# Kernel tuning notes

Measured on AMD Instinct MI355X. Metric: run time of the kernel, lower is better.

## Reference

```python
import functools
import jax, jax.numpy as jnp
from jax import lax

D_MODEL = 2048
BATCH = 4
SEQ = 4096
DEPTH = 1
DEC_BATCH = 128
DEC_SEQ = 8
PAST_LEN = 16384

ATTN_HEADS = 16
ATTN_KV_HEADS = 4
ATTN_HEAD_DIM = 64
ATTN_GROUP = ATTN_HEADS // ATTN_KV_HEADS
WINDOW = 128
ATTN_WIDTH = ATTN_HEADS * ATTN_HEAD_DIM
KV_WIDTH = ATTN_KV_HEADS * ATTN_HEAD_DIM
HGRN_HEADS = 8
HGRN_DK = 128
HGRN_DV = 128
HGRN_KW = HGRN_HEADS * HGRN_DK
HGRN_VW = HGRN_HEADS * HGRN_DV
HGRN_CHUNK = 64
MIX_WIDTH = ATTN_WIDTH + HGRN_VW
IN_PROJ_WIDTH = ATTN_WIDTH + 2 * KV_WIDTH + 2 * HGRN_KW + 2 * HGRN_VW
IN_PROJ_SPLITS = (ATTN_WIDTH,
                  ATTN_WIDTH + KV_WIDTH,
                  ATTN_WIDTH + 2 * KV_WIDTH,
                  ATTN_WIDTH + 2 * KV_WIDTH + HGRN_KW,
                  ATTN_WIDTH + 2 * KV_WIDTH + 2 * HGRN_KW,
                  ATTN_WIDTH + 2 * KV_WIDTH + 2 * HGRN_KW + HGRN_VW)
MEM_TOKENS = 256
MEM_HEADS = 4
MEM_HEAD_DIM = 128
MEM_WIDTH = MEM_HEADS * MEM_HEAD_DIM
D_FF = 5632
FFN_RESIDUAL = 0.5
EPS = 1e-6


def rmsnorm(x, g):
    xf = x.astype(jnp.float32)
    y = xf * lax.rsqrt(jnp.mean(xf * xf, axis=-1, keepdims=True) + EPS)
    return (y * g.astype(jnp.float32)).astype(x.dtype)


def half_ffn(x, g_pre, g_post, w_gate, w_up, w_down):
    h = rmsnorm(x, g_pre)
    f = (jax.nn.silu(h @ w_gate) * (h @ w_up)) @ w_down
    return x + FFN_RESIDUAL * rmsnorm(f, g_post)


def alibi_slopes():
    return 2.0 ** (-8.0 * jnp.arange(1, ATTN_HEADS + 1, dtype=jnp.float32) / ATTN_HEADS)


def sink_attention(q, k, v, qpos, kpos, sinks):
    s = jnp.einsum('bnqhgd,bnkhd->bnhgqk', q, k).astype(jnp.float32) * (ATTN_HEAD_DIM ** -0.5)
    dist = qpos[:, :, None] - kpos[:, None, :]
    valid = (kpos[:, None, :] >= 0) & (dist >= 0) & (dist < WINDOW)
    slopes = alibi_slopes().reshape(ATTN_KV_HEADS, ATTN_GROUP)[:, :, None, None]
    s = s - slopes * dist[None, :, None, None].astype(jnp.float32)
    s = jnp.where(valid[None, :, None, None], s, -jnp.inf)
    sink = sinks.astype(jnp.float32).reshape(ATTN_KV_HEADS, ATTN_GROUP)[:, :, None, None]
    m = jnp.maximum(jnp.max(s, axis=-1, keepdims=True), sink)
    p = jnp.exp(s - m)
    p = p / (jnp.sum(p, axis=-1, keepdims=True) + jnp.exp(sink - m))
    return jnp.einsum('bnhgqk,bnkhd->bnqhgd', p.astype(v.dtype), v)


def window_attention_prompt(q, k, v, sinks):
    B, S = q.shape[:2]
    nb = S // WINDOW
    qb = q.reshape(B, nb, WINDOW, ATTN_KV_HEADS, ATTN_GROUP, ATTN_HEAD_DIM)
    kb = k.reshape(B, nb, WINDOW, ATTN_KV_HEADS, ATTN_HEAD_DIM)
    vb = v.reshape(B, nb, WINDOW, ATTN_KV_HEADS, ATTN_HEAD_DIM)

    def band(a):
        prev = jnp.concatenate([jnp.zeros_like(a[:, :1]), a[:, :-1]], axis=1)
        return jnp.concatenate([prev, a], axis=2)

    start = jnp.arange(nb)[:, None] * WINDOW
    qpos = start + jnp.arange(WINDOW)[None, :]
    kpos = start - WINDOW + jnp.arange(2 * WINDOW)[None, :]
    o = sink_attention(qb, band(kb), band(vb), qpos, kpos, sinks)
    return o.reshape(B, S, ATTN_WIDTH), k[:, -WINDOW:], v[:, -WINDOW:]


def window_attention_sample(q, k, v, sinks, cache_k, cache_v):
    B, T = q.shape[:2]
    kk = jnp.concatenate([cache_k, k], axis=1)
    vv = jnp.concatenate([cache_v, v], axis=1)
    qpos = (PAST_LEN + jnp.arange(T))[None, :]
    kpos = (PAST_LEN - WINDOW + jnp.arange(WINDOW + T))[None, :]
    o = sink_attention(q[:, None], kk[:, None], vv[:, None], qpos, kpos, sinks)
    return o.reshape(B, T, ATTN_WIDTH), kk[:, -WINDOW:], vv[:, -WINDOW:]


def hgrn2_features(q_raw, f_raw, i_raw, lower_bound):
    B, T = q_raw.shape[:2]
    shp = (B, T, HGRN_HEADS, HGRN_DK)
    fr = f_raw.astype(jnp.float32).reshape(shp)
    lb = lower_bound.reshape(HGRN_HEADS, HGRN_DK)
    logf = jnp.log(lb + (1.0 - lb) * jax.nn.sigmoid(fr))
    k = (1.0 - lb) * jax.nn.sigmoid(-fr)
    q = jax.nn.silu(q_raw.astype(jnp.float32)).reshape(shp)
    v = i_raw.astype(jnp.float32).reshape(B, T, HGRN_HEADS, HGRN_DV)
    return q, k, v, logf


def hgrn2_chunked(q, k, v, logf, S0, chunk):
    B, T = q.shape[:2]
    n = T // chunk

    def to_chunks(a):
        return jnp.moveaxis(a.reshape(B, n, chunk, *a.shape[2:]), 1, 0)

    causal = jnp.tril(jnp.ones((chunk, chunk), dtype=bool))[None, :, :, None, None]

    def step(S, inp):
        qc, kc, vc, lc = inp
        L = jnp.cumsum(lc, axis=1)
        diff = L[:, :, None] - L[:, None, :]
        decay = jnp.exp(jnp.where(causal, diff, -jnp.inf))
        A = jnp.einsum('bthk,btshk,bshk->bhts', qc, decay, kc)
        o = jnp.einsum('bhts,bshv->bthv', A, vc) + jnp.einsum('bthk,bhkv->bthv', qc * jnp.exp(L), S)
        L_end = L[:, -1]
        S_new = jnp.exp(L_end)[..., None] * S + jnp.einsum(
            'bshk,bshv->bhkv', kc * jnp.exp(L_end[:, None] - L), vc)
        return S_new, o

    S_fin, o = lax.scan(step, S0.astype(jnp.float32),
                        (to_chunks(q), to_chunks(k), to_chunks(v), to_chunks(logf)))
    o = jnp.moveaxis(o, 0, 1).reshape(B, T, HGRN_HEADS, HGRN_DV)
    return o, S_fin


def memory_kv(mem, g, w_k, w_v):
    B = mem.shape[0]
    m = rmsnorm(mem, g)
    k = (m @ w_k).reshape(B, -1, MEM_HEADS, MEM_HEAD_DIM)
    v = (m @ w_v).reshape(B, -1, MEM_HEADS, MEM_HEAD_DIM)
    return k, v


def memory_attention(h, mem_k, mem_v, w_q, w_o):
    B, T = h.shape[:2]
    q = (h @ w_q).reshape(B, T, MEM_HEADS, MEM_HEAD_DIM)
    s = jnp.einsum('bthd,bmhd->bhtm', q, mem_k).astype(jnp.float32) * (MEM_HEAD_DIM ** -0.5)
    p = jax.nn.softmax(s, axis=-1).astype(mem_v.dtype)
    o = jnp.einsum('bhtm,bmhd->bthd', p, mem_v).reshape(B, T, MEM_WIDTH)
    return o @ w_o


def trunk_layer(x, mem_k, mem_v, window_mixer, recurrent_mixer, p):
    x = half_ffn(x, p['ffn1_norm_pre'], p['ffn1_norm_post'], p['ffn1_w_gate'], p['ffn1_w_up'], p['ffn1_w_down'])
    B, T = x.shape[:2]
    h = rmsnorm(x, p['mix_norm_pre'])
    q_a, k_a, v_a, q_h, f_h, i_h, g_h = jnp.split(h @ p['w_in'], IN_PROJ_SPLITS, axis=-1)
    q_a = q_a.reshape(B, T, ATTN_KV_HEADS, ATTN_GROUP, ATTN_HEAD_DIM)
    k_a = k_a.reshape(B, T, ATTN_KV_HEADS, ATTN_HEAD_DIM)
    v_a = v_a.reshape(B, T, ATTN_KV_HEADS, ATTN_HEAD_DIM)
    o_a, win_k, win_v = window_mixer(q_a, k_a, v_a, p['attn_sinks'])
    hq, hk, hv, hlogf = hgrn2_features(q_h, f_h, i_h, p['lower_bound'])
    o_h, S = recurrent_mixer(hq, hk, hv, hlogf)
    a = rmsnorm(o_a, p['attn_out_gain'])
    r = rmsnorm(o_h.astype(x.dtype), p['hgrn_out_gain']).reshape(B, T, HGRN_VW) * jax.nn.silu(g_h)
    mixed = jnp.concatenate([a, r], axis=-1) @ p['w_out']
    x = x + rmsnorm(mixed, p['mix_norm_post'])
    h = rmsnorm(x, p['mem_norm_pre'])
    x = x + rmsnorm(memory_attention(h, mem_k, mem_v, p['w_mem_q'], p['w_mem_o']), p['mem_norm_post'])
    x = half_ffn(x, p['ffn2_norm_pre'], p['ffn2_norm_post'], p['ffn2_w_gate'], p['ffn2_w_up'], p['ffn2_w_down'])
    return x, win_k, win_v, S


def setup_inputs(seed: int = 0) -> dict:
    key = jax.random.key(seed)
    keys = iter(jax.random.split(key, 40))

    def nrm(shape, scale):
        return scale * jax.random.normal(next(keys), shape, jnp.float32)

    def gain(width):
        return 1.0 + 0.01 * nrm((DEPTH, width), 1.0)

    return {
        'x_prompt': nrm((BATCH, SEQ, D_MODEL), 1.0),
        'x_sample': nrm((DEC_BATCH, DEC_SEQ, D_MODEL), 1.0),
        'mem_prompt': nrm((BATCH, MEM_TOKENS, D_MODEL), 1.0),
        'cache_win_k': nrm((DEPTH, DEC_BATCH, WINDOW, ATTN_KV_HEADS, ATTN_HEAD_DIM), 1.0),
        'cache_win_v': nrm((DEPTH, DEC_BATCH, WINDOW, ATTN_KV_HEADS, ATTN_HEAD_DIM), 1.0),
        'state_hgrn': nrm((DEPTH, DEC_BATCH, HGRN_HEADS, HGRN_DK, HGRN_DV), 0.5),
        'cache_mem_k': nrm((DEPTH, DEC_BATCH, MEM_TOKENS, MEM_HEADS, MEM_HEAD_DIM), 1.0),
        'cache_mem_v': nrm((DEPTH, DEC_BATCH, MEM_TOKENS, MEM_HEADS, MEM_HEAD_DIM), 1.0),
        'ffn1_norm_pre': gain(D_MODEL),
        'ffn1_norm_post': gain(D_MODEL),
        'ffn1_w_gate': nrm((DEPTH, D_MODEL, D_FF), D_MODEL ** -0.5),
        'ffn1_w_up': nrm((DEPTH, D_MODEL, D_FF), D_MODEL ** -0.5),
        'ffn1_w_down': nrm((DEPTH, D_FF, D_MODEL), D_FF ** -0.5),
        'mix_norm_pre': gain(D_MODEL),
        'mix_norm_post': gain(D_MODEL),
        'w_in': nrm((DEPTH, D_MODEL, IN_PROJ_WIDTH), D_MODEL ** -0.5),
        'attn_sinks': nrm((DEPTH, ATTN_HEADS), 1.0),
        'hgrn_lb_logits': nrm((DEPTH + 1, HGRN_KW), 0.5),
        'attn_out_gain': gain(ATTN_WIDTH),
        'hgrn_out_gain': gain(HGRN_DV),
        'w_out': nrm((DEPTH, MIX_WIDTH, D_MODEL), MIX_WIDTH ** -0.5),
        'mem_norm_pre': gain(D_MODEL),
        'mem_norm_post': gain(D_MODEL),
        'mem_norm_kv': gain(D_MODEL),
        'w_mem_q': nrm((DEPTH, D_MODEL, MEM_WIDTH), D_MODEL ** -0.5),
        'w_mem_k': nrm((DEPTH, D_MODEL, MEM_WIDTH), D_MODEL ** -0.5),
        'w_mem_v': nrm((DEPTH, D_MODEL, MEM_WIDTH), D_MODEL ** -0.5),
        'w_mem_o': nrm((DEPTH, MEM_WIDTH, D_MODEL), MEM_WIDTH ** -0.5),
        'ffn2_norm_pre': gain(D_MODEL),
        'ffn2_norm_post': gain(D_MODEL),
        'ffn2_w_gate': nrm((DEPTH, D_MODEL, D_FF), D_MODEL ** -0.5),
        'ffn2_w_up': nrm((DEPTH, D_MODEL, D_FF), D_MODEL ** -0.5),
        'ffn2_w_down': nrm((DEPTH, D_FF, D_MODEL), D_FF ** -0.5),
    }


def reference(x_prompt, x_sample, mem_prompt, cache_win_k, cache_win_v, state_hgrn, cache_mem_k, cache_mem_v,
              ffn1_norm_pre, ffn1_norm_post, ffn1_w_gate, ffn1_w_up, ffn1_w_down,
              mix_norm_pre, mix_norm_post, w_in, attn_sinks, hgrn_lb_logits, attn_out_gain, hgrn_out_gain, w_out,
              mem_norm_pre, mem_norm_post, mem_norm_kv, w_mem_q, w_mem_k, w_mem_v, w_mem_o,
              ffn2_norm_pre, ffn2_norm_post, ffn2_w_gate, ffn2_w_up, ffn2_w_down):
    lower_bounds = jnp.cumsum(jax.nn.softmax(hgrn_lb_logits.astype(jnp.float32), axis=0), axis=0)
    y_p = x_prompt
    y_s = x_sample
# ... rest of the reference not shown
```

## Files before the change

kernel.hip:

```cpp
#include <hip/hip_runtime.h>
#include <hip/hip_cooperative_groups.h>
#include <cstdio>
#include <cstdint>
namespace cg = cooperative_groups;

#define LAS __attribute__((address_space(3)))
typedef unsigned short bf16;
typedef short bf16x8 __attribute__((ext_vector_type(8)));
typedef short s16x4 __attribute__((ext_vector_type(4)));
typedef float f32x4 __attribute__((ext_vector_type(4)));
typedef float f32x2 __attribute__((ext_vector_type(2)));
typedef unsigned u32x4 __attribute__((ext_vector_type(4)));
typedef unsigned u32x2 __attribute__((ext_vector_type(2)));
typedef __bf16 bf16x2_t __attribute__((ext_vector_type(2)));

constexpr int DM = 2048, DFF = 5632, NIN = 5632;
constexpr int MP = 16384, MS = 1024, MT = MP + MS;
constexpr int SEQ = 4096, PAST = 16384;
constexpr int ZQA = 0, ZKA = 1024, ZVA = 1280, ZHQ = 1536, ZHF = 2560, ZHI = 3584, ZHG = 4608;
constexpr float EPS = 1e-6f;
constexpr size_t O_Y = 0, O_PWK = 35651584, O_PWV = 35782656, O_PH = 35913728, O_PMK = 36438016, O_PMV = 36962304,
                 O_SWK = 37486592, O_SWV = 41680896, O_SH = 45875200;
constexpr size_t MiB = 1048576;
constexpr size_t WS_WGU = 0, WS_WD = 44 * MiB, WS_WIN = 66 * MiB, WS_WOUT = 88 * MiB, WS_WMQ = 96 * MiB, WS_WMKV = 98 * MiB, WS_WMO = 102 * MiB,
// ... 559 lines not shown
                const float sg = sigmoidf_(fraw); cum[cc] += __logf(lb[cc] + omlb[cc] * sg); L[cc][i] = cum[cc]; kk[cc][i] = omlb[cc] * (1.0f - sg); qq[cc][i] = siluf_(qraw); }
        LAS float* tot = (LAS float*)(lds + TOT);
        *(LAS f32x2*)(tot + tq8 * 128 + c0) = (f32x2){cum[0], cum[1]};
        LDS_BARRIER();
        float pre[2] = {0.f, 0.f}, Lmid[2] = {0.f, 0.f}, Lend[2] = {0.f, 0.f};
#pragma unroll
        for (int g = 0; g < 8; ++g) { const f32x2 tv = *(const LAS f32x2*)(tot + g * 128 + c0);
#pragma unroll
            for (int cc = 0; cc < 2; ++cc) { pre[cc] += (g < tq8) ? tv[cc] : 0.f; Lmid[cc] += (g < 4) ? tv[cc] : 0.f; Lend[cc] += tv[cc]; } }
        unsigned kh[2][4], vp[2][4];
#pragma unroll
        for (int i = 0; i < 8; ++i) { const int t = tq8 * 8 + i; float qt[2], kt[2], qlv[2], qhv[2]; unsigned short khv[2];
#pragma unroll
            for (int cc = 0; cc < 2; ++cc) { const float Lt = pre[cc] + L[cc][i];
                qt[cc] = qq[cc][i] * __expf(fminf(Lt - Lmid[cc], 80.f)); kt[cc] = kk[cc][i] * __expf(fminf(Lmid[cc] - Lt, 80.f));
                qlv[cc] = qq[cc][i] * __expf(Lt); qhv[cc] = qq[cc][i] * __expf(Lbase[cc] + Lt); khv[cc] = f2bf(kk[cc][i] * __expf(Lend[cc] - Lt)); }
            *(LAS unsigned*)(lds + QT + t * 272 + c0 * 2) = pk2(qt[0], qt[1]); *(LAS unsigned*)(lds + KT + t * 272 + c0 * 2) = pk2(kt[0], kt[1]);
            *(LAS unsigned*)(lds + QL + t * 272 + c0 * 2) = pk2(qlv[0], qlv[1]);
            *(unsigned*)(QH + (r0 + t) * 1024 + h * 128 + c0) = pk2(qhv[0], qhv[1]);
            const unsigned v0 = R.v[i] & 0xffffu, v1 = R.v[i] >> 16;
            if (i & 1) { kh[0][i >> 1] |= (unsigned)khv[0] << 16; kh[1][i >> 1] |= (unsigned)khv[1] << 16; vp[0][i >> 1] |= v0 << 16; vp[1][i >> 1] |= v1 << 16; }
            else { kh[0][i >> 1] = khv[0]; kh[1][i >> 1] = khv[1]; vp[0][i >> 1] = v0; vp[1][i >> 1] = v1; } }
#pragma unroll
        for (int cc = 0; cc < 2; ++cc) { *(LAS u32x4*)(lds + KH + (c0 + cc) * 144 + tq8 * 16) = (u32x4){kh[cc][0], kh[cc][1], kh[cc][2], kh[cc][3]};
            *(LAS u32x4*)(lds + VT + (c0 + cc) * 144 + tq8 * 16) = (u32x4){vp[cc][0], vp[cc][1], vp[cc][2], vp[cc][3]}; }
        if (tq8 == 0) *(LAS f32x2*)(lds + DCL + c0 * 4) = (f32x2){__expf(Lend[0]), __expf(Lend[1])};
        Lbase[0] += Lend[0]; Lbase[1] += Lend[1];
    }
    LDS_BARRIER();
    {
        const int ti = wave >> 1;
#pragma unroll
        for (int q = 0; q < 2; ++q) { const int si = (wave & 1) * 2 + q; f32x4 a = (f32x4){0.f, 0.f, 0.f, 0.f};
#pragma unroll
            for (int ks = 0; ks < 4; ++ks) { const bf16x8 af = *(const LAS bf16x8*)(lds + QT + (ti * 16 + fr) * 272 + (ks * 32 + fq * 8) * 2), bfv = *(const LAS bf16x8*)(lds + KT + (si * 16 + fr) * 272 + (ks * 32 + fq * 8) * 2);
                a = MFMA16(af, bfv, a); }
#pragma unroll
            for (int jj = 0; jj < 4; ++jj) { const int t = ti * 16 + fq * 4 + jj, s = si * 16 + fr; const float v = (s <= t) ? a[jj] : 0.f; *(LAS unsigned short*)(lds + AM + t * 144 + s * 2) = f2bf(v); } }
    }
    LDS_BARRIER();
    {
        const int ti = wave >> 1; bf16x8 bm[2], ql[4];
#pragma unroll
        for (int kk = 0; kk < 2; ++kk) bm[kk] = *(const LAS bf16x8*)(lds + AM + (ti * 16 + fr) * 144 + (kk * 32 + fq * 8) * 2);
#pragma unroll
        for (int ks = 0; ks < 4; ++ks) ql[ks] = *(const LAS bf16x8*)(lds + QL + (ti * 16 + fr) * 272 + (ks * 32 + fq * 8) * 2);
#pragma unroll
        for (int q = 0; q < 4; ++q) { const int dvt = (wave & 1) * 4 + q; f32x4 o = (f32x4){0.f, 0.f, 0.f, 0.f};
#pragma unroll
            for (int kk = 0; kk < 2; ++kk) { const bf16x8 af = *(const LAS bf16x8*)(lds + VT + (dvt * 16 + fr) * 144 + (kk * 32 + fq * 8) * 2); o = MFMA16(af, bm[kk], o); }
            if (j > 0) {
#pragma unroll
                for (int ks = 0; ks < 4; ++ks) { const bf16x8 sf = *(const LAS bf16x8*)(lds + UCT + (dvt * 16 + fr) * 272 + (ks * 32 + fq * 8) * 2); o = MFMA16(sf, ql[ks], o); } }
            *(u32x2*)(OI + (r0 + ti * 16 + fr) * 1024 + h * 128 + dvt * 16 + fq * 4) = (u32x2){pk2(o[0], o[1]), pk2(o[2], o[3])}; }
        bf16x8 ka[2];
#pragma unroll
        for (int kk = 0; kk < 2; ++kk) ka[kk] = *(const LAS bf16x8*)(lds + KH + (wave * 16 + fr) * 144 + (kk * 32 + fq * 8) * 2);
        const f32x4 dvec = *(const LAS f32x4*)(lds + DCL + (wave * 16 + fq * 4) * 4);
#pragma unroll
        for (int dvt = 0; dvt < 8; ++dvt) { f32x4 uu = uc[dvt] * dvec;
#pragma unroll
            for (int kk = 0; kk < 2; ++kk) { const bf16x8 bv = *(const LAS bf16x8*)(lds + VT + (dvt * 16 + fr) * 144 + (kk * 32 + fq * 8) * 2); uu = MFMA16(ka[kk], bv, uu); }
            uc[dvt] = uu; }
    }
    LDS_BARRIER();
#pragma unroll
    for (int dvt = 0; dvt < 8; ++dvt) *(LAS u32x2*)(lds + UCT + (dvt * 16 + fr) * 272 + (wave * 16 + fq * 4) * 2) = (u32x2){pk2(uc[dvt][0], uc[dvt][1]), pk2(uc[dvt][2], uc[dvt][3])};
}
__device__ __forceinline__ void hgrn_passB(const bf16* UT, const float* DC, bf16* ST, float* PH, int gtid, int gthreads) {
    for (int e = gtid; e < 32 * 4096; e += gthreads) { const int seq = e >> 12, rem = e & 4095, dv = rem >> 5, dk = (rem & 31) * 4;
        u32x2 uw[16]; f32x4 Dv[16];
#pragma unroll
        for (int c = 0; c < 16; ++c) { const size_t u = (size_t)seq * 16 + c; uw[c] = *(const u32x2*)(UT + u * 16384 + dv * 128 + dk); Dv[c] = *(const f32x4*)(DC + u * 128 + dk); }
        f32x4 S = (f32x4){0.f, 0.f, 0.f, 0.f};
#pragma unroll
        for (int c = 0; c < 16; ++c) { const size_t u = (size_t)seq * 16 + c;
            const f32x4 U = (f32x4){bflo(uw[c].x), bfhi(uw[c].x), bflo(uw[c].y), bfhi(uw[c].y)};
            u32x2 w; w.x = pk2(S[0], S[1]); w.y = pk2(S[2], S[3]); *(u32x2*)(ST + u * 16384 + dv * 128 + dk) = w;
            S = Dv[c] * S + U; }
#pragma unroll
        for (int j = 0; j < 4; ++j) PH[(size_t)seq * 16384 + (dk + j) * 128 + dv] = S[j];
    }
}
struct PassCRaw { u32x4 q[4]; u32x2 o[4]; u32x4 s[16]; };
__device__ __forceinline__ void hgrn_passC_load(PassCRaw& R, int u, const bf16* QH, const bf16* OI, const bf16* ST, int wave, int lane) {
    const int c = u & 63, h = (u >> 6) & 7, b = u >> 9; const int fr = lane & 15, fq = lane >> 4; const size_t row = (size_t)b * SEQ + c * 64 + (wave >> 1) * 16 + fr;
#pragma unroll
    for (int ks = 0; ks < 4; ++ks) R.q[ks] = ld8_bf16(QH + row * 1024 + h * 128 + ks * 32 + fq * 8);
#pragma unroll
    for (int q = 0; q < 4; ++q) R.o[q] = *(const u32x2*)(OI + row * 1024 + h * 128 + ((wave & 1) * 4 + q) * 16 + fq * 4);
#pragma unroll
    for (int q = 0; q < 4; ++q)
#pragma unroll
        for (int ks = 0; ks < 4; ++ks) R.s[q * 4 + ks] = ld8_bf16(ST + (size_t)(u >> 2) * 16384 + (((wave & 1) * 4 + q) * 16 + fr) * 128 + ks * 32 + fq * 8);
}
__device__ __forceinline__ void hgrn_passC_unit(int u, const PassCRaw& R, bf16* HB, int wave, int lane) {
    const int c = u & 63, h = (u >> 6) & 7, b = u >> 9; const int fr = lane & 15, fq = lane >> 4; const size_t r0 = (size_t)b * SEQ + c * 64;
    const int ti = wave >> 1; const size_t row = r0 + ti * 16 + fr;
#pragma unroll
    for (int q = 0; q < 4; ++q) { const int dvt = (wave & 1) * 4 + q;
        f32x4 o = (f32x4){bflo(R.o[q].x), bfhi(R.o[q].x), bflo(R.o[q].y), bfhi(R.o[q].y)};
#pragma unroll
        for (int ks = 0; ks < 4; ++ks) o = MFMA16(__builtin_bit_cast(bf16x8, R.s[q * 4 + ks]), __builtin_bit_cast(bf16x8, R.q[ks]), o);
        u32x2 w; w.x = pk2(o[0], o[1]); w.y = pk2(o[2], o[3]); *(u32x2*)(HB + row * DM + 1024 + h * 128 + dvt * 16 + fq * 4) = w; }
}
__device__ __forceinline__ void hgrn_sample_unit(int unit, const bf16* Z, const float* lbl, const float* S0, float* S1, bf16* HB, LAS unsigned char* lds, int tid) {
    LAS float* Fl = (LAS float*)lds; LAS float* Kk = Fl + 1024; LAS float* Qq = Fl + 2048; LAS float* Vv = Fl + 3072; LAS float* red = Fl + 4096;
    const int h = unit & 7, b = unit >> 3; const size_t r0 = (size_t)MP + b * 8;
    const int dv4 = tid & 31, dkg = tid >> 5; const size_t sb = (size_t)unit * 16384;
    f32x4 S[8], op[8];
#pragma unroll
    for (int i = 0; i < 8; ++i) S[i] = *(const f32x4*)(S0 + sb + (dkg * 8 + i) * 128 + dv4 * 4);
    if (tid < 128) { const int ch = tid; const float l0 = lbl[h * 128 + ch], l1 = lbl[1024 + h * 128 + ch]; const float lb = 1.0f / (1.0f + __expf(l1 - l0)), omlb = 1.0f - lb;
#pragma unroll
        for (int t = 0; t < 8; ++t) { const bf16* zr = Z + (r0 + t) * NIN + h * 128 + ch; const float fraw = bf2f(zr[ZHF]), qraw = bf2f(zr[ZHQ]); const float sg = sigmoidf_(fraw);
            Fl[t * 128 + ch] = lb + omlb * sg; Kk[t * 128 + ch] = omlb * (1.0f - sg); Qq[t * 128 + ch] = siluf_(qraw); } }
    else if (tid < 256) { const int ch = tid - 128;
#pragma unroll
        for (int t = 0; t < 8; ++t) Vv[t * 128 + ch] = bf2f(Z[(r0 + t) * NIN + ZHI + h * 128 + ch]); }
    LDS_BARRIER();
#pragma unroll
    for (int t = 0; t < 8; ++t) { const f32x4 v = *(const LAS f32x4*)(Vv + t * 128 + dv4 * 4); f32x4 acc = (f32x4){0.f, 0.f, 0.f, 0.f};
#pragma unroll
        for (int i = 0; i < 8; ++i) { const int dk = dkg * 8 + i; const float f = Fl[t * 128 + dk], k = Kk[t * 128 + dk], q = Qq[t * 128 + dk]; S[i] = S[i] * f + v * k; acc = acc + S[i] * q; }
        op[t] = acc; }
#pragma unroll
    for (int i = 0; i < 8; ++i) *(f32x4*)(S1 + sb + (dkg * 8 + i) * 128 + dv4 * 4) = S[i];
#pragma unroll
    for (int t = 0; t < 8; ++t) *(LAS f32x4*)(red + (dkg * 8 + t) * 128 + dv4 * 4) = op[t];
    LDS_BARRIER();
    for (int o = tid; o < 1024; o += 512) { const int t = o >> 7, dv = o & 127; float s = 0.f;
#pragma unroll
        for (int g = 0; g < 16; ++g) s += red[(g * 8 + t) * 128 + dv];
        HB[(r0 + t) * DM + 1024 + h * 128 + dv] = f2bf(s); }
    LDS_BARRIER();
}
__device__ __forceinline__ void mix_norm_rows(bf16* HB, const bf16* Z, const float* ga, const float* gh, int gw, int NGW, int lane) {
    float gav[16], ghv[16];
#pragma unroll
    for (int i = 0; i < 8; ++i) { gav[i] = ga[lane * 8 + i]; gav[8 + i] = ga[512 + lane * 8 + i]; }
#pragma unroll
    for (int i = 0; i < 16; ++i) ghv[i] = gh[(lane & 7) * 16 + i];
    int row = gw;
    u32x4 c[6], n[6];
#pragma unroll
    for (int i = 0; i < 6; ++i) { c[i] = (u32x4){0u, 0u, 0u, 0u}; n[i] = c[i]; }
    if (row < MT) { const bf16* hr = HB + (size_t)row * DM; const bf16* zr = Z + (size_t)row * NIN + ZHG + lane * 16;
        c[0] = *(const u32x4*)(hr + lane * 8); c[1] = *(const u32x4*)(hr + 512 + lane * 8); c[2] = *(const u32x4*)(hr + 1024 + lane * 16); c[3] = *(const u32x4*)(hr + 1024 + lane * 16 + 8);
        c[4] = *(const u32x4*)zr; c[5] = *(const u32x4*)(zr + 8); }
    while (row < MT) {
        const int nrow = row + NGW;
        if (nrow < MT) { const bf16* hr = HB + (size_t)nrow * DM; const bf16* zr = Z + (size_t)nrow * NIN + ZHG + lane * 16;
            n[0] = *(const u32x4*)(hr + lane * 8); n[1] = *(const u32x4*)(hr + 512 + lane * 8); n[2] = *(const u32x4*)(hr + 1024 + lane * 16); n[3] = *(const u32x4*)(hr + 1024 + lane * 16 + 8);
            n[4] = *(const u32x4*)zr; n[5] = *(const u32x4*)(zr + 8); }
        bf16* hr = HB + (size_t)row * DM;
        {   float v[16];
#pragma unroll
            for (int i = 0; i < 4; ++i) { v[2 * i] = bflo(c[0][i]); v[2 * i + 1] = bfhi(c[0][i]); v[8 + 2 * i] = bflo(c[1][i]); v[8 + 2 * i + 1] = bfhi(c[1][i]); }
            float ss = 0.f;
#pragma unroll
            for (int i = 0; i < 16; ++i) ss += v[i] * v[i];
            const float rstd = rsqrtf(wave_sum(ss) * (1.0f / 1024.0f) + EPS);
#pragma unroll
            for (int i = 0; i < 16; ++i) v[i] *= rstd * gav[i];
            *(u32x4*)(hr + lane * 8) = (u32x4){pk2(v[0], v[1]), pk2(v[2], v[3]), pk2(v[4], v[5]), pk2(v[6], v[7])};
            *(u32x4*)(hr + 512 + lane * 8) = (u32x4){pk2(v[8], v[9]), pk2(v[10], v[11]), pk2(v[12], v[13]), pk2(v[14], v[15])}; }
        {   float v[16], g[16];
#pragma unroll
            for (int i = 0; i < 4; ++i) { v[2 * i] = bflo(c[2][i]); v[2 * i + 1] = bfhi(c[2][i]); v[8 + 2 * i] = bflo(c[3][i]); v[8 + 2 * i + 1] = bfhi(c[3][i]);
                g[2 * i] = bflo(c[4][i]); g[2 * i + 1] = bfhi(c[4][i]); g[8 + 2 * i] = bflo(c[5][i]); g[8 + 2 * i + 1] = bfhi(c[5][i]); }
            float ss = 0.f;
#pragma unroll
            for (int i = 0; i < 16; ++i) ss += v[i] * v[i];
            ss += __shfl_xor(ss, 1); ss += __shfl_xor(ss, 2); ss += __shfl_xor(ss, 4);
            const float rstd = rsqrtf(ss * (1.0f / 128.0f) + EPS);
#pragma unroll
            for (int i = 0; i < 16; ++i) v[i] = v[i] * rstd * ghv[i] * siluf_(g[i]);
            *(u32x4*)(hr + 1024 + lane * 16) = (u32x4){pk2(v[0], v[1]), pk2(v[2], v[3]), pk2(v[4], v[5]), pk2(v[6], v[7])};
            *(u32x4*)(hr + 1024 + lane * 16 + 8) = (u32x4){pk2(v[8], v[9]), pk2(v[10], v[11]), pk2(v[12], v[13]), pk2(v[14], v[15])}; }
#pragma unroll
        for (int i = 0; i < 6; ++i) c[i] = n[i];
        row = nrow;
    }
}
__device__ __forceinline__ void win_outputs(const bf16* Z, const float* cK, const float* cV, float* out, int gtid, int gthreads) {
    for (int e = gtid; e < 2 * 4 * 128 * 64; e += gthreads) { const int which = e >> 15, r = e & 32767, c4 = (r & 63) * 4, t = (r >> 6) & 127, b = r >> 13;
        const bf16* z = Z + (size_t)(b * SEQ + SEQ - 128 + t) * NIN + (which ? ZVA : ZKA) + c4; const u32x2 w = *(const u32x2*)z;
        *(f32x4*)(out + (which ? O_PWV : O_PWK) + ((size_t)(b * 128 + t) * 256 + c4)) = (f32x4){bflo(w.x), bfhi(w.x), bflo(w.y), bfhi(w.y)}; }
    for (int e = gtid; e < 2 * 128 * 8 * 64; e += gthreads) { const int which = e >> 16, r = e & 65535, c4 = (r & 63) * 4, t = (r >> 6) & 7, b = r >> 9;
        const bf16* z = Z + (size_t)(MP + b * 8 + t) * NIN + (which ? ZVA : ZKA) + c4; const u32x2 w = *(const u32x2*)z;
        *(f32x4*)(out + (which ? O_SWV : O_SWK) + ((size_t)(b * 128 + 120 + t) * 256 + c4)) = (f32x4){bflo(w.x), bfhi(w.x), bflo(w.y), bfhi(w.y)}; }
}
__device__ __forceinline__ void win_cache_copy(const float* cK, const float* cV, float* out, int gtid, int gthreads) {
    constexpr int BLK = 120 * 64, TOT = 2 * 128 * BLK;
    for (int e0 = gtid; e0 < TOT; e0 += 8 * gthreads) { f32x4 v[8];
#pragma unroll
        for (int k = 0; k < 8; ++k) { const int e = e0 + k * gthreads; if (e < TOT) { const int wb = e / BLK, i = e - wb * BLK, which = wb >> 7, b = wb & 127; v[k] = *(const f32x4*)((which ? cV : cK) + (size_t)(b * 128 + 8) * 256 + (size_t)i * 4); } }
#pragma unroll
        for (int k = 0; k < 8; ++k) { const int e = e0 + k * gthreads; if (e < TOT) { const int wb = e / BLK, i = e - wb * BLK, which = wb >> 7, b = wb & 127; *(f32x4*)(out + (which ? O_SWV : O_SWK) + (size_t)(b * 128) * 256 + (size_t)i * 4) = v[k]; } } }
}

#define RLX_AGENT __ATOMIC_RELAXED, __HIP_MEMORY_SCOPE_AGENT
#define XB_TMO      128
#define XB_XCNT(j)  (256  + 64 * (j))
#define XB_XSUB(j)  (1280 + 64 * (j))
#define XB_XGEN(j)  (2304 + 64 * (j))
#define XB_TOP      3328
#define XB_TOPGEN   3392
#define XCD_BAR_WORDS 3456
#define XB_SPIN_CAP (1u << 18)

__device__ __forceinline__ unsigned xb_ld(unsigned* p)              { return __hip_atomic_load(p, __ATOMIC_RELAXED, __HIP_MEMORY_SCOPE_AGENT); }
__device__ __forceinline__ unsigned xb_add(unsigned* p, unsigned v) { return __hip_atomic_fetch_add(p, v, __ATOMIC_RELAXED, __HIP_MEMORY_SCOPE_AGENT); }
__device__ __forceinline__ unsigned xb_xcc_id() { return (unsigned)__builtin_amdgcn_s_getreg((3 << 11) | 20) & 0xFu; }
#define XB_SPIN(cond, bar) do { unsigned _sp = 0; while (cond) { __builtin_amdgcn_s_sleep(1); \
    if ((++_sp & 255u) == 0u) { if (xb_ld(&(bar)[XB_TMO])) break; if (_sp > XB_SPIN_CAP) { atomicAdd(&(bar)[XB_TMO], 1u); break; } } } } while (0)

struct XcdBarrier {
    unsigned* bar; unsigned x;
    volatile LAS unsigned* st;
};

__device__ __forceinline__ XcdBarrier xcd_barrier_post(unsigned* bar, volatile LAS unsigned* st) {
    XcdBarrier b; b.bar = bar; b.x = xb_xcc_id(); b.st = st;
    if (threadIdx.x == 0) (void)xb_add(&bar[XB_XCNT(b.x)], 1u);
    return b;
}
__device__ __forceinline__ void xcd_barrier_complete(unsigned* bar, unsigned x, unsigned& nloc, unsigned& nx) {
    const unsigned G = gridDim.x * gridDim.y * gridDim.z;
    unsigned sum, cnt, mine, sp = 0u;
    for (;;) {
        sum = 0u; cnt = 0u; mine = 0u;
#pragma unroll
        for (unsigned j = 0; j < 16; ++j) { const unsigned c = xb_ld(&bar[XB_XCNT(j)]); sum += c; cnt += (c > 0u) ? 1u : 0u; mine = (j == x) ? c : mine; }
        if (sum == G) break;
        __builtin_amdgcn_s_sleep(1);
        if ((++sp & 255u) == 0u) { if (xb_ld(&bar[XB_TMO])) break; if (sp > XB_SPIN_CAP) { atomicAdd(&bar[XB_TMO], 1u); break; } }
    }
    nloc = mine > 0u ? mine : 1u; nx = cnt > 0u ? cnt : 1u;
}

__device__ __forceinline__ void xcd_barrier(const XcdBarrier& b) {
    asm volatile("s_waitcnt vmcnt(0)" ::: "memory");
    __syncthreads();
    if (threadIdx.x == 0) {
        unsigned* bar = b.bar;
        __builtin_amdgcn_s_waitcnt(0);
        unsigned nloc = b.st[0], nx = b.st[1];
        if (nloc == 0u) { xcd_barrier_complete(bar, b.x, nloc, nx); b.st[0] = nloc; b.st[1] = nx; }
        const unsigned old = xb_add(&bar[XB_XSUB(b.x)], 1u);
        const unsigned gen = old / nloc;
        if (old + 1u == (gen + 1u) * nloc) {
            __builtin_amdgcn_fence(__ATOMIC_RELEASE, "agent");
            asm volatile("s_waitcnt vmcnt(0)" ::: "memory");
            const unsigned og = xb_add(&bar[XB_TOP], 1u);
            const unsigned tg = og / nx;
            if (og + 1u == (tg + 1u) * nx) xb_add(&bar[XB_TOPGEN], 1u);
            else XB_SPIN(xb_ld(&bar[XB_TOPGEN]) == tg, bar);
            __builtin_amdgcn_fence(__ATOMIC_ACQUIRE, "agent");
            xb_add(&bar[XB_XGEN(b.x)], 1u);
            asm volatile("s_waitcnt vmcnt(0)" ::: "memory");
        } else {
            XB_SPIN(xb_ld(&bar[XB_XGEN(b.x)]) == gen, bar);
            __builtin_amdgcn_fence(__ATOMIC_ACQUIRE, "agent");
            asm volatile("s_waitcnt vmcnt(0)" ::: "memory");
// ... 2 lines not shown
    __syncthreads();
}

__global__ void __launch_bounds__(512, 2) mega_fwd(Params p) {
    extern __shared__ __attribute__((aligned(16))) unsigned char lds_raw[];
    cg::grid_group grid = cg::this_grid();
    LAS unsigned char* lds = (LAS unsigned char*)lds_raw;
    const int tid = threadIdx.x, lane = tid & 63, wave = __builtin_amdgcn_readfirstlane(tid >> 6);
    const int G = gridDim.x, bx = blockIdx.x, gw = bx * 8 + wave, NGW = G * 8, gtid = bx * 512 + tid, gthreads = G * 512;
    unsigned char* ws = p.ws; float* out = p.out;
    bf16* W_GU = (bf16*)(ws + WS_WGU); bf16* W_D = (bf16*)(ws + WS_WD); bf16* W_IN = (bf16*)(ws + WS_WIN); bf16* W_OUT = (bf16*)(ws + WS_WOUT);
    bf16* W_MQ = (bf16*)(ws + WS_WMQ); bf16* W_MKV = (bf16*)(ws + WS_WMKV); bf16* W_MO = (bf16*)(ws + WS_WMO); bf16* MEMN = (bf16*)(ws + WS_MEMN);
    bf16* MK = (bf16*)(ws + WS_MK); bf16* MV = (bf16*)(ws + WS_MV); float* DC = (float*)(ws + WS_DC); bf16* HB = (bf16*)(ws + WS_HBUF);
    bf16* ACT = (bf16*)(ws + WS_ACT); bf16* Z = ACT; bf16* Fm = (bf16*)(ws + WS_F); bf16* UT = (bf16*)(ws + WS_F);     bf16* OI = (bf16*)(ws + WS_OI + 64 * MiB - 32 * MiB); float* PART = (float*)(ws + WS_OI);
    bf16* QH = (bf16*)(ws + WS_QH); bf16* ST = (bf16*)(ws + WS_ST); bf16* QM = (bf16*)(ws + WS_QMEM); bf16* OM = (bf16*)(ws + WS_OMEM);
    float* X = out + O_Y;
    bf16* XB = (bf16*)(ws + WS_XB);
    LAS float* scr = (LAS float*)(lds + wave * 8448);
    volatile LAS unsigned* bst = (volatile LAS unsigned*)(lds + LDS_BYTES - 64);
    if (tid < 16) bst[tid] = 0u;
    __syncthreads();
    XcdBarrier xbar = xcd_barrier_post((unsigned*)(ws + WS_BAR), bst);
#define GSYNC() xcd_barrier(xbar)

    if (PHMASK & (1u << 0)) {
    wt_matrix(p.in[10], DM, DFF, W_GU, 1, 0, scr, gw, NGW, lane);
    wt_matrix(p.in[11], DM, DFF, W_GU, 2, 0, scr, gw, NGW, lane);
    norm_rows<0, false, true, false, 0>(nullptr, nullptr, p.in[0], p.in[1], MP, MT, nullptr, nullptr, nullptr, 0.f, nullptr, p.in[8], HB, lds, tid, gw, NGW, lane);
    norm_rows<0, false, true, false, 0>(nullptr, nullptr, p.in[2], p.in[2], 1024, 1024, nullptr, nullptr, nullptr, 0.f, nullptr, p.in[23], MEMN, lds, tid, gw, NGW, lane);
    }
    GSYNC();
    if (PHMASK & (1u << 1)) {
    { pg8::Gemm g{HB, W_GU, MT, 2 * DFF, DM}; pg8::StaticOrder S; S.init(MT, 2 * DFF, G, bx, DM); pg8::EpiSwiglu E{ACT, DFF};
      pg8::gemm_phase<pg8::EpiSwiglu, pg8::StaticOrder, true, true>(lds, g, S, E); }
    if (G == 256 && bx >= 176) {
        const int gw2 = (bx - 176) * 8 + wave, ngw2 = 80 * 8;
        wt_matrix(p.in[12], DFF, DM, W_D, 0, 0, scr, gw2, ngw2, lane);
        wt_matrix(p.in[15], DM, NIN, W_IN, 0, 0, scr, gw2, ngw2, lane); }
    else if (G != 256) { wt_matrix(p.in[12], DFF, DM, W_D, 0, 0, scr, gw, NGW, lane); wt_matrix(p.in[15], DM, NIN, W_IN, 0, 0, scr, gw, NGW, lane); }
    }
    GSYNC();
    if (PHMASK & (1u << 2)) {
    { pg8::Gemm g{ACT, W_D, MT, DM, DFF}; pg8::TailOrder S; S.init(DM, G, bx, DFF); pg8::EpiF32 E{Fm, DM, PART};
      pg8::gemm_phase<pg8::EpiF32, pg8::TailOrder, true, true>(lds, g, S, E); }
    }
    GSYNC();
    if (PHMASK & (1u << 3)) {
    norm_rows<0, true, true, true, 1>(Fm, PART, p.in[0], p.in[1], MP, MT, nullptr, XB, nullptr, 0.5f, p.in[9], p.in[13], HB, lds, tid, gw, NGW, lane);
    }
    GSYNC();
    if (PHMASK & (1u << 4)) {
    { pg8::Gemm g{HB, W_IN, MT, NIN, DM}; pg8::StaticOrder S; S.init(MT, NIN, G, bx, DM); pg8::EpiBf16 E{Z, NIN};
      pg8::gemm_phase<pg8::EpiBf16, pg8::StaticOrder, true, true>(lds, g, S, E); }
    { const bool tail = (G == 256 && bx >= 216); const int gw2 = tail ? (bx - 216) * 8 + wave : gw, ngw2 = tail ? 40 * 8 : NGW;
      if (tail || G != 256) {
        wt_matrix(p.in[20], DM, DM, W_OUT, 0, 0, scr, gw2, ngw2, lane);
        wt_matrix(p.in[24], DM, 512, W_MQ, 0, 0, scr, gw2, ngw2, lane);
        wt_matrix(p.in[25], DM, 512, W_MKV, 0, 0, scr, gw2, ngw2, lane);
        wt_matrix(p.in[26], DM, 512, W_MKV, 0, 512, scr, gw2, ngw2, lane);
        wt_matrix(p.in[27], 512, DM, W_MO, 0, 0, scr, gw2, ngw2, lane); } }
    }
    GSYNC();
    if (PHMASK & (1u << 5)) {
    { PassARaw Rc, Rn; f32x4 uc[8]; float Lbase[2] = {0.f, 0.f};
#pragma unroll
      for (int i = 0; i < 8; ++i) uc[i] = (f32x4){0.f, 0.f, 0.f, 0.f};
      int U = bx, j = 0;
      if (U < 512) hgrn_passA_load(Rc, (U >> 4) * 64 + (U & 15) * 4, Z, tid);
      while (U < 512) {
          int Un = U, jn = j + 1; if (jn == 4) { jn = 0; Un = U + G; }
          if (Un < 512) hgrn_passA_load(Rn, (Un >> 4) * 64 + (Un & 15) * 4 + jn, Z, tid);
          if (j == 0) { Lbase[0] = 0.f; Lbase[1] = 0.f;
#pragma unroll
              for (int i = 0; i < 8; ++i) uc[i] = (f32x4){0.f, 0.f, 0.f, 0.f}; }
          hgrn_passA4_sub((U >> 4) * 64 + (U & 15) * 4 + j, j, Rc, Z, p.in[17], QH, OI, uc, Lbase, lds, tid, wave, lane);
          if (j == 3) { const int fr = lane & 15, fq = lane >> 4;
#pragma unroll
              for (int dvt = 0; dvt < 8; ++dvt) *(u32x2*)(UT + (size_t)U * 16384 + (dvt * 16 + fr) * 128 + wave * 16 + fq * 4) = (u32x2){pk2(uc[dvt][0], uc[dvt][1]), pk2(uc[dvt][2], uc[dvt][3])};
              if (tid < 64) { DC[(size_t)U * 128 + 2 * tid] = __expf(Lbase[0]); DC[(size_t)U * 128 + 2 * tid + 1] = __expf(Lbase[1]); } }
          Rc = Rn; U = Un; j = jn; }
      __syncthreads(); }
    for (int u = bx; u < 512; u += G) win_attn_prompt_unit(u, Z, HB, p.in[16], lds, tid, wave, lane);
    for (int u = bx; u < 512; u += G) win_attn_sample_unit(u, Z, p.in[3], p.in[4], HB, p.in[16], lds, tid, wave, lane);
    for (int u = bx; u < 1024; u += G) hgrn_sample_unit(u, Z, p.in[17], p.in[5], out + O_SH, HB, lds, tid);
    __syncthreads();
    win_outputs(Z, p.in[3], p.in[4], out, gtid, gthreads);
    }
    GSYNC();
    if (PHMASK & (1u << 6)) {
    hgrn_passB(UT, DC, ST, out + O_PH, gtid, gthreads);
    }
    GSYNC();
    if (PHMASK & (1u << 7)) {
    { PassCRaw Rc, Rn; int u = bx; if (u < 2048) hgrn_passC_load(Rc, u, QH, OI, ST, wave, lane);
      while (u < 2048) { const int un = u + G; if (un < 2048) hgrn_passC_load(Rn, un, QH, OI, ST, wave, lane);
          hgrn_passC_unit(u, Rc, HB, wave, lane); Rc = Rn; u = un; } }
    }
    GSYNC();
    if (PHMASK & (1u << 8)) {
    mix_norm_rows(HB, Z, p.in[18], p.in[19], gw, NGW, lane);
    }
    GSYNC();
    if (PHMASK & (1u << 9)) {
    { pg8::Gemm g{HB, W_OUT, MT, DM, DM}; pg8::TailOrder S; S.init(DM, G, bx, DM); pg8::EpiF32 E{Fm, DM, PART};
      pg8::gemm_phase<pg8::EpiF32, pg8::TailOrder, true, true>(lds, g, S, E); }
    }
    GSYNC();
    if (PHMASK & (1u << 10)) {
    norm_rows<1, true, true, true, 1>(Fm, PART, nullptr, nullptr, MT, MT, XB, XB, nullptr, 1.0f, p.in[14], p.in[21], HB, lds, tid, gw, NGW, lane);
    }
    GSYNC();
    if (PHMASK & (1u << 11)) {
    { pg8::Gemm g{HB, W_MQ, MT, 512, DM}; pg8::StaticOrder S; S.init(MT, 512, G, bx, DM); pg8::EpiBf16 E{QM, 512};
      pg8::gemm_phase<pg8::EpiBf16, pg8::StaticOrder, true, true>(lds, g, S, E); }
    { pg8::Gemm g{MEMN, W_MKV, 1024, 1024, DM}; pg8::StaticOrder S; S.init(1024, 1024, G, (bx + G - 136) % G, DM); pg8::EpiMemKV E{out + O_PMK, out + O_PMV, MK, MV};
      pg8::gemm_phase<pg8::EpiMemKV, pg8::StaticOrder, true, true>(lds, g, S, E); }
    { const bool tail = (G == 256 && bx >= 152); const int gw2 = tail ? (bx - 152) * 8 + wave : gw, ngw2 = tail ? 104 * 8 : NGW;
      if (tail || G != 256) {
        wt_matrix(p.in[32], DFF, DM, W_D, 0, 0, scr, gw2, ngw2, lane);
        wt_matrix(p.in[31], DM, DFF, W_GU, 2, 0, scr, gw2, ngw2, lane); } }
    }
    GSYNC();
    if (PHMASK & (1u << 12)) {
    for (int u = bx; u < 256; u += G) mem_attn_prompt_unit(u, QM, MK, MV, OM, lds, tid, wave, lane);
    for (int u = bx; u < 512; u += G) mem_attn_sample_unit(u, QM, p.in[6], p.in[7], OM, lds, tid, wave, lane);
    }
    GSYNC();
    if (PHMASK & (1u << 13)) {
    { pg8::Gemm g{OM, W_MO, MT, DM, 512}; pg8::StaticOrder S; S.init(MT, DM, G, bx, 512); pg8::EpiF32 E{Fm, DM, nullptr};
      pg8::gemm_phase<pg8::EpiF32, pg8::StaticOrder, true, true>(lds, g, S, E); }
    { const bool tail = (G == 256 && bx >= 32); const int gw2 = tail ? (bx - 32) * 8 + wave : gw, ngw2 = tail ? 224 * 8 : NGW;
      if (tail || G != 256) wt_matrix(p.in[30], DM, DFF, W_GU, 1, 0, scr, gw2, ngw2, lane); }
    }
    GSYNC();
    if (PHMASK & (1u << 14)) {
    norm_rows<1, true, true, false, 1>(Fm, nullptr, nullptr, nullptr, MT, MT, XB, XB, nullptr, 1.0f, p.in[22], p.in[28], HB, lds, tid, gw, NGW, lane);
    }
    GSYNC();
    if (PHMASK & (1u << 15)) {
    { pg8::Gemm g{HB, W_GU, MT, 2 * DFF, DM}; pg8::StaticOrder S; S.init(MT, 2 * DFF, G, bx, DM); pg8::EpiSwiglu E{ACT, DFF};
      pg8::gemm_phase<pg8::EpiSwiglu, pg8::StaticOrder, true, true>(lds, g, S, E); }
    if (G == 256) { if (bx >= 176) win_cache_copy(p.in[3], p.in[4], out, (bx - 176) * 512 + tid, 80 * 512); }
    else win_cache_copy(p.in[3], p.in[4], out, gtid, gthreads);
    }
    GSYNC();
    if (PHMASK & (1u << 16)) {
    { pg8::Gemm g{ACT, W_D, MT, DM, DFF}; pg8::TailOrder S; S.init(DM, G, bx, DFF); pg8::EpiF32 E{Fm, DM, PART};
      pg8::gemm_phase<pg8::EpiF32, pg8::TailOrder, true, true>(lds, g, S, E); }
    }
    GSYNC();
    if (PHMASK & (1u << 17)) {
    norm_rows<1, true, false, true, 2>(Fm, PART, nullptr, nullptr, MT, MT, XB, nullptr, X, 0.5f, p.in[29], nullptr, nullptr, lds, tid, gw, NGW, lane);
    }
    if (G == 0x7ffffff0) grid.sync();
}

extern "C" void kernel_launch(void* const* d_in, const int* in_sizes, int n_in, void* d_out, int out_size, void* d_ws, size_t ws_size, hipStream_t stream) {
    static int grid = 0;
    if (grid == 0) {
        if (n_in != 33 || ws_size < WS_END2) { fprintf(stderr, "kernel_launch: unexpected n_in %d / ws %zu\n", n_in, ws_size); grid = -1; return; }
        int dev = 0, cus = 0, per_cu = 0;
        hipGetDevice(&dev); hipDeviceGetAttribute(&cus, hipDeviceAttributeMultiprocessorCount, dev);
        hipFuncSetAttribute((const void*)mega_fwd, hipFuncAttributeMaxDynamicSharedMemorySize, LDS_BYTES);
        hipOccupancyMaxActiveBlocksPerMultiprocessor(&per_cu, (const void*)mega_fwd, 512, LDS_BYTES);
        if (per_cu < 1) { fprintf(stderr, "kernel_launch: occupancy query says %d blocks/CU\n", per_cu); per_cu = 1; }
        (void)hipGetLastError();
        grid = cus * 1;
    }
    if (grid < 0) return;
    if (hipMemsetAsync((char*)d_ws + WS_BAR, 0, 16384, stream) != hipSuccess) { fprintf(stderr, "memset failed\n"); return; }
    Params p{};
    for (int i = 0; i < 33; ++i) p.in[i] = (const float*)d_in[i];
    p.out = (float*)d_out; p.ws = (unsigned char*)d_ws;
    void* args[] = {&p};
    hipError_t e = hipLaunchCooperativeKernel((const void*)mega_fwd, dim3(grid), dim3(512), args, LDS_BYTES, stream);
    if (e != hipSuccess) fprintf(stderr, "cooperative launch failed: %s (grid %d)\n", hipGetErrorString(e), grid);
}
```

Baseline: 3.232 ms.

## Fuse HGRN per-head RMSNorm and output gate into pass C and sample unit

The HGRN head RMSNorm and silu output-gate multiply move into the pass-C inter-chunk MFMA unit and the decode sample unit. Each wave now covers all 128 value columns of a row, so the norm can be reduced in registers. The separate mix-norm phase keeps only the attention-half RMSNorm and now runs inside phase 7, which removes one grid-wide sync and one read/write of the HGRN half of HB. The trade-off is that pass C drops its software prefetch of the next unit's operands and holds more registers per wave (32 state fragments), which may lower occupancy.

After: 3.214 ms (median of 2 runs). About the same (-0.5%).

```diff
diff --git a/kernel.hip b/kernel.hip
--- a/kernel.hip
+++ b/kernel.hip
@@ -665,29 +665,35 @@
         for (int j = 0; j < 4; ++j) PH[(size_t)seq * 16384 + (dk + j) * 128 + dv] = S[j];
     }
 }
-struct PassCRaw { u32x4 q[4]; u32x2 o[4]; u32x4 s[16]; };
-__device__ __forceinline__ void hgrn_passC_load(PassCRaw& R, int u, const bf16* QH, const bf16* OI, const bf16* ST, int wave, int lane) {
-    const int c = u & 63, h = (u >> 6) & 7, b = u >> 9; const int fr = lane & 15, fq = lane >> 4; const size_t row = (size_t)b * SEQ + c * 64 + (wave >> 1) * 16 + fr;
-#pragma unroll
-    for (int ks = 0; ks < 4; ++ks) R.q[ks] = ld8_bf16(QH + row * 1024 + h * 128 + ks * 32 + fq * 8);
-#pragma unroll
-    for (int q = 0; q < 4; ++q) R.o[q] = *(const u32x2*)(OI + row * 1024 + h * 128 + ((wave & 1) * 4 + q) * 16 + fq * 4);
-#pragma unroll
-    for (int q = 0; q < 4; ++q)
-#pragma unroll
-        for (int ks = 0; ks < 4; ++ks) R.s[q * 4 + ks] = ld8_bf16(ST + (size_t)(u >> 2) * 16384 + (((wave & 1) * 4 + q) * 16 + fr) * 128 + ks * 32 + fq * 8);
-}
-__device__ __forceinline__ void hgrn_passC_unit(int u, const PassCRaw& R, bf16* HB, int wave, int lane) {
-    const int c = u & 63, h = (u >> 6) & 7, b = u >> 9; const int fr = lane & 15, fq = lane >> 4; const size_t r0 = (size_t)b * SEQ + c * 64;
-    const int ti = wave >> 1; const size_t row = r0 + ti * 16 + fr;
-#pragma unroll
-    for (int q = 0; q < 4; ++q) { const int dvt = (wave & 1) * 4 + q;
-        f32x4 o = (f32x4){bflo(R.o[q].x), bfhi(R.o[q].x), bflo(R.o[q].y), bfhi(R.o[q].y)};
-#pragma unroll
-        for (int ks = 0; ks < 4; ++ks) o = MFMA16(__builtin_bit_cast(bf16x8, R.s[q * 4 + ks]), __builtin_bit_cast(bf16x8, R.q[ks]), o);
-        u32x2 w; w.x = pk2(o[0], o[1]); w.y = pk2(o[2], o[3]); *(u32x2*)(HB + row * DM + 1024 + h * 128 + dvt * 16 + fq * 4) = w; }
-}
-__device__ __forceinline__ void hgrn_sample_unit(int unit, const bf16* Z, const float* lbl, const float* S0, float* S1, bf16* HB, LAS unsigned char* lds, int tid) {
+__device__ __forceinline__ void hgrn_passC_unit(int u2, const bf16* QH, const bf16* ST, const bf16* OI, const bf16* Z, const float* gh, bf16* HB, int wave, int lane) {
+    const int cu = u2 & 31, h = (u2 >> 5) & 7, b = u2 >> 8; const int fr = lane & 15, fq = lane >> 4;
+    const int c = 2 * cu + (wave >> 2), ti = wave & 3; const size_t us = (size_t)(b * 8 + h) * 16 + (c >> 2); const size_t row = (size_t)b * SEQ + c * 64 + ti * 16 + fr;
+    bf16x8 qf[4]; u32x2 ow[8], gwv[8];
+#pragma unroll
+    for (int ks = 0; ks < 4; ++ks) qf[ks] = __builtin_bit_cast(bf16x8, ld8_bf16(QH + row * 1024 + h * 128 + ks * 32 + fq * 8));
+#pragma unroll
+    for (int dvt = 0; dvt < 8; ++dvt) { ow[dvt] = *(const u32x2*)(OI + row * 1024 + h * 128 + dvt * 16 + fq * 4); gwv[dvt] = *(const u32x2*)(Z + row * NIN + ZHG + h * 128 + dvt * 16 + fq * 4); }
+    u32x4 sfr[32];
+#pragma unroll
+    for (int dvt = 0; dvt < 8; ++dvt)
+#pragma unroll
+        for (int ks = 0; ks < 4; ++ks) sfr[dvt * 4 + ks] = ld8_bf16(ST + us * 16384 + (dvt * 16 + fr) * 128 + ks * 32 + fq * 8);
+    __builtin_amdgcn_sched_barrier(0);
+    f32x4 o[8]; float ss = 0.f;
+#pragma unroll
+    for (int dvt = 0; dvt < 8; ++dvt) { o[dvt] = (f32x4){bflo(ow[dvt].x), bfhi(ow[dvt].x), bflo(ow[dvt].y), bfhi(ow[dvt].y)};
+#pragma unroll
+        for (int ks = 0; ks < 4; ++ks) o[dvt] = MFMA16(__builtin_bit_cast(bf16x8, sfr[dvt * 4 + ks]), qf[ks], o[dvt]);
+        ss += (o[dvt][0] * o[dvt][0] + o[dvt][1] * o[dvt][1]) + (o[dvt][2] * o[dvt][2] + o[dvt][3] * o[dvt][3]); }
+    ss += __shfl_xor(ss, 16); ss += __shfl_xor(ss, 32);
+    const float rstd = rsqrtf(ss * (1.0f / 128.0f) + EPS);
+#pragma unroll
+    for (int dvt = 0; dvt < 8; ++dvt) { const f32x4 g = *(const f32x4*)(gh + dvt * 16 + fq * 4);
+        const float g0 = bflo(gwv[dvt].x), g1 = bfhi(gwv[dvt].x), g2 = bflo(gwv[dvt].y), g3 = bfhi(gwv[dvt].y);
+        const float r0 = o[dvt][0] * rstd * g[0] * siluf_(g0), r1 = o[dvt][1] * rstd * g[1] * siluf_(g1), r2 = o[dvt][2] * rstd * g[2] * siluf_(g2), r3 = o[dvt][3] * rstd * g[3] * siluf_(g3);
+        *(u32x2*)(HB + row * DM + 1024 + h * 128 + dvt * 16 + fq * 4) = (u32x2){pk2(r0, r1), pk2(r2, r3)}; }
+}
+__device__ __forceinline__ void hgrn_sample_unit(int unit, const bf16* Z, const float* lbl, const float* gh, const float* S0, float* S1, bf16* HB, LAS unsigned char* lds, int tid) {
     LAS float* Fl = (LAS float*)lds; LAS float* Kk = Fl + 1024; LAS float* Qq = Fl + 2048; LAS float* Vv = Fl + 3072; LAS float* red = Fl + 4096;
     const int h = unit & 7, b = unit >> 3; const size_t r0 = (size_t)MP + b * 8;
     const int dv4 = tid & 31, dkg = tid >> 5; const size_t sb = (size_t)unit * 16384;
@@ -712,58 +718,37 @@
 #pragma unroll
     for (int t = 0; t < 8; ++t) *(LAS f32x4*)(red + (dkg * 8 + t) * 128 + dv4 * 4) = op[t];
     LDS_BARRIER();
-    for (int o = tid; o < 1024; o += 512) { const int t = o >> 7, dv = o & 127; float s = 0.f;
-#pragma unroll
-        for (int g = 0; g < 16; ++g) s += red[(g * 8 + t) * 128 + dv];
-        HB[(r0 + t) * DM + 1024 + h * 128 + dv] = f2bf(s); }
-    LDS_BARRIER();
-}
-__device__ __forceinline__ void mix_norm_rows(bf16* HB, const bf16* Z, const float* ga, const float* gh, int gw, int NGW, int lane) {
-    float gav[16], ghv[16];
+    {   const int t = tid >> 6, ln = tid & 63; float s0 = 0.f, s1 = 0.f;
+#pragma unroll
+        for (int g = 0; g < 16; ++g) { s0 += red[(g * 8 + t) * 128 + ln]; s1 += red[(g * 8 + t) * 128 + 64 + ln]; }
+        const float rstd = rsqrtf(wave_sum(s0 * s0 + s1 * s1) * (1.0f / 128.0f) + EPS);
+        const bf16* zg = Z + (r0 + t) * NIN + ZHG + h * 128; bf16* ho = HB + (r0 + t) * DM + 1024 + h * 128;
+        ho[ln] = f2bf(s0 * rstd * gh[ln] * siluf_(bf2f(zg[ln]))); ho[64 + ln] = f2bf(s1 * rstd * gh[64 + ln] * siluf_(bf2f(zg[64 + ln]))); }
+    LDS_BARRIER();
+}
+__device__ __forceinline__ void attn_norm_rows(bf16* HB, const float* ga, int gw, int NGW, int lane) {
+    float gav[16];
 #pragma unroll
     for (int i = 0; i < 8; ++i) { gav[i] = ga[lane * 8 + i]; gav[8 + i] = ga[512 + lane * 8 + i]; }
-#pragma unroll
-    for (int i = 0; i < 16; ++i) ghv[i] = gh[(lane & 7) * 16 + i];
     int row = gw;
-    u32x4 c[6], n[6];
-#pragma unroll
-    for (int i = 0; i < 6; ++i) { c[i] = (u32x4){0u, 0u, 0u, 0u}; n[i] = c[i]; }
-    if (row < MT) { const bf16* hr = HB + (size_t)row * DM; const bf16* zr = Z + (size_t)row * NIN + ZHG + lane * 16;
-        c[0] = *(const u32x4*)(hr + lane * 8); c[1] = *(const u32x4*)(hr + 512 + lane * 8); c[2] = *(const u32x4*)(hr + 1024 + lane * 16); c[3] = *(const u32x4*)(hr + 1024 + lane * 16 + 8);
-        c[4] = *(const u32x4*)zr; c[5] = *(const u32x4*)(zr + 8); }
+    u32x4 c0 = (u32x4){0u, 0u, 0u, 0u}, c1 = c0, n0 = c0, n1 = c0;
+    if (row < MT) { const bf16* hr = HB + (size_t)row * DM; c0 = *(const u32x4*)(hr + lane * 8); c1 = *(const u32x4*)(hr + 512 + lane * 8); }
     while (row < MT) {
         const int nrow = row + NGW;
-        if (nrow < MT) { const bf16* hr = HB + (size_t)nrow * DM; const bf16* zr = Z + (size_t)nrow * NIN + ZHG + lane * 16;
-            n[0] = *(const u32x4*)(hr + lane * 8); n[1] = *(const u32x4*)(hr + 512 + lane * 8); n[2] = *(const u32x4*)(hr + 1024 + lane * 16); n[3] = *(const u32x4*)(hr + 1024 + lane * 16 + 8);
-            n[4] = *(const u32x4*)zr; n[5] = *(const u32x4*)(zr + 8); }
+        if (nrow < MT) { const bf16* hr = HB + (size_t)nrow * DM; n0 = *(const u32x4*)(hr + lane * 8); n1 = *(const u32x4*)(hr + 512 + lane * 8); }
         bf16* hr = HB + (size_t)row * DM;
-        {   float v[16];
-#pragma unroll
-            for (int i = 0; i < 4; ++i) { v[2 * i] = bflo(c[0][i]); v[2 * i + 1] = bfhi(c[0][i]); v[8 + 2 * i] = bflo(c[1][i]); v[8 + 2 * i + 1] = bfhi(c[1][i]); }
-            float ss = 0.f;
-#pragma unroll
-            for (int i = 0; i < 16; ++i) ss += v[i] * v[i];
-            const float rstd = rsqrtf(wave_sum(ss) * (1.0f / 1024.0f) + EPS);
-#pragma unroll
-            for (int i = 0; i < 16; ++i) v[i] *= rstd * gav[i];
-            *(u32x4*)(hr + lane * 8) = (u32x4){pk2(v[0], v[1]), pk2(v[2], v[3]), pk2(v[4], v[5]), pk2(v[6], v[7])};
-            *(u32x4*)(hr + 512 + lane * 8) = (u32x4){pk2(v[8], v[9]), pk2(v[10], v[11]), pk2(v[12], v[13]), pk2(v[14], v[15])}; }
-        {   float v[16], g[16];
-#pragma unroll
-            for (int i = 0; i < 4; ++i) { v[2 * i] = bflo(c[2][i]); v[2 * i + 1] = bfhi(c[2][i]); v[8 + 2 * i] = bflo(c[3][i]); v[8 + 2 * i + 1] = bfhi(c[3][i]);
-                g[2 * i] = bflo(c[4][i]); g[2 * i + 1] = bfhi(c[4][i]); g[8 + 2 * i] = bflo(c[5][i]); g[8 + 2 * i + 1] = bfhi(c[5][i]); }
-            float ss = 0.f;
-#pragma unroll
-            for (int i = 0; i < 16; ++i) ss += v[i] * v[i];
-            ss += __shfl_xor(ss, 1); ss += __shfl_xor(ss, 2); ss += __shfl_xor(ss, 4);
-            const float rstd = rsqrtf(ss * (1.0f / 128.0f) + EPS);
-#pragma unroll
-            for (int i = 0; i < 16; ++i) v[i] = v[i] * rstd * ghv[i] * siluf_(g[i]);
-            *(u32x4*)(hr + 1024 + lane * 16) = (u32x4){pk2(v[0], v[1]), pk2(v[2], v[3]), pk2(v[4], v[5]), pk2(v[6], v[7])};
-            *(u32x4*)(hr + 1024 + lane * 16 + 8) = (u32x4){pk2(v[8], v[9]), pk2(v[10], v[11]), pk2(v[12], v[13]), pk2(v[14], v[15])}; }
-#pragma unroll
-        for (int i = 0; i < 6; ++i) c[i] = n[i];
-        row = nrow;
+        float v[16];
+#pragma unroll
+        for (int i = 0; i < 4; ++i) { v[2 * i] = bflo(c0[i]); v[2 * i + 1] = bfhi(c0[i]); v[8 + 2 * i] = bflo(c1[i]); v[8 + 2 * i + 1] = bfhi(c1[i]); }
+        float ss = 0.f;
+#pragma unroll
+        for (int i = 0; i < 16; ++i) ss += v[i] * v[i];
+        const float rstd = rsqrtf(wave_sum(ss) * (1.0f / 1024.0f) + EPS);
+#pragma unroll
+        for (int i = 0; i < 16; ++i) v[i] *= rstd * gav[i];
+        *(u32x4*)(hr + lane * 8) = (u32x4){pk2(v[0], v[1]), pk2(v[2], v[3]), pk2(v[4], v[5]), pk2(v[6], v[7])};
+        *(u32x4*)(hr + 512 + lane * 8) = (u32x4){pk2(v[8], v[9]), pk2(v[10], v[11]), pk2(v[12], v[13]), pk2(v[14], v[15])};
+        c0 = n0; c1 = n1; row = nrow;
     }
 }
 __device__ __forceinline__ void win_outputs(const bf16* Z, const float* cK, const float* cV, float* out, int gtid, int gthreads) {
@@ -932,7 +917,7 @@
       __syncthreads(); }
     for (int u = bx; u < 512; u += G) win_attn_prompt_unit(u, Z, HB, p.in[16], lds, tid, wave, lane);
     for (int u = bx; u < 512; u += G) win_attn_sample_unit(u, Z, p.in[3], p.in[4], HB, p.in[16], lds, tid, wave, lane);
-    for (int u = bx; u < 1024; u += G) hgrn_sample_unit(u, Z, p.in[17], p.in[5], out + O_SH, HB, lds, tid);
+    for (int u = bx; u < 1024; u += G) hgrn_sample_unit(u, Z, p.in[17], p.in[19], p.in[5], out + O_SH, HB, lds, tid);
     __syncthreads();
     win_outputs(Z, p.in[3], p.in[4], out, gtid, gthreads);
     }
@@ -942,13 +927,8 @@
     }
     GSYNC();
     if (PHMASK & (1u << 7)) {
-    { PassCRaw Rc, Rn; int u = bx; if (u < 2048) hgrn_passC_load(Rc, u, QH, OI, ST, wave, lane);
-      while (u < 2048) { const int un = u + G; if (un < 2048) hgrn_passC_load(Rn, un, QH, OI, ST, wave, lane);
-          hgrn_passC_unit(u, Rc, HB, wave, lane); Rc = Rn; u = un; } }
-    }
-    GSYNC();
-    if (PHMASK & (1u << 8)) {
-    mix_norm_rows(HB, Z, p.in[18], p.in[19], gw, NGW, lane);
+    for (int u = bx; u < 1024; u += G) hgrn_passC_unit(u, QH, ST, OI, Z, p.in[19], HB, wave, lane);
+    attn_norm_rows(HB, p.in[18], gw, NGW, lane);
     }
     GSYNC();
     if (PHMASK & (1u << 9)) {
```
